# Optimization experiments

Hardware: AMD Instinct MI355X
Metric: run time of the kernel (lower is better)

Reference implementation:

```python
"""Hybrid conditioned decoder trunk: DEPTH layers of (parallel-head-group token mixing + PEER channel mixing).

Inputs:
  x               (BATCH, SEQ, D_MODEL)  residual stream
  c               (BATCH, D_MODEL)       per-sequence conditioning vector
  rel_bias        (N_BUCKETS, N_Q_HEADS) T5 relative-position bias table, shared by all layers
  per-layer parameters stacked on a leading DEPTH axis (see setup_inputs)
Output:
  (BATCH, SEQ, D_MODEL)

Each layer:
  h   = RMSNorm(x) * (1 + scale1) + shift1                       (adaLN from c)
  P   = h @ W_in, columns split into head groups of three mixers:
        A: short gated conv      y = B * conv3(C * h_c)
        B: sliding-window GQA (window 128) + QK-norm + T5 bias + per-head sinks
        C: chunked spatial gating y = u * (tril(W_s) LN(v) + b) inside 128-position chunks
  x   = x + gate1 * (concat_g RMSNorm_g(y_g) @ W_out)
  h2  = RMSNorm(x) * (1 + scale2) + shift2
  x   = x + gate2 * PEER(h2)   (product-key retrieval over 128^2 single-neuron experts)
"""
import math
import jax, jax.numpy as jnp
from jax import lax
import numpy as np

D_MODEL = 1024
BATCH = 8
SEQ = 4096
DEPTH = 4

D_MIX = D_MODEL
HEAD_DIM = 64
N_Q_HEADS = 8
N_KV_HEADS = 2
GQA_GROUP = N_Q_HEADS // N_KV_HEADS
D_ATTN = N_Q_HEADS * HEAD_DIM
D_KV = N_KV_HEADS * HEAD_DIM
WINDOW = 128
ATT_BLOCK = 128
N_BUCKETS = 32
MAX_DISTANCE = 128
D_CONV = D_MIX // 4
CONV_WIDTH = 3
D_SGU = D_MIX // 4
SGU_GROUPS = 4
SGU_GROUP_DIM = D_SGU // SGU_GROUPS
SGU_CHUNK = 128
IN_SPLITS = (D_ATTN, D_KV, D_KV, D_CONV, D_CONV, D_CONV, D_SGU, D_SGU)
D_IN = D_ATTN + 2 * D_KV + 3 * D_CONV + 2 * D_SGU
PEER_HEADS = 8
PEER_TOPK = 16
N_KEYS = 128
N_EXPERTS = N_KEYS * N_KEYS
PEER_QDIM = 256
PEER_HALF = PEER_QDIM // 2
PEER_TOKEN_BLOCK = 128
EPS = 1e-6
NEG_INF = -1e30


def rms_norm(x, g):
    xf = x.astype(jnp.float32)
    y = xf * lax.rsqrt(jnp.mean(xf * xf, axis=-1, keepdims=True) + EPS)
    return (y * g.astype(jnp.float32)).astype(x.dtype)


def t5_causal_bucket(dist):
    max_exact = N_BUCKETS // 2
    d = jnp.maximum(dist, 0)
    log_ratio = jnp.log(jnp.maximum(d, 1).astype(jnp.float32) / max_exact) / math.log(MAX_DISTANCE / max_exact)
    large = max_exact + (log_ratio * (N_BUCKETS - max_exact)).astype(jnp.int32)
    large = jnp.minimum(large, N_BUCKETS - 1)
    return jnp.where(d < max_exact, d, large)


def sliding_window_attention(q, k, v, sink, rel_bias):
    B, S = q.shape[0], q.shape[1]
    nb = S // ATT_BLOCK
    qb = q.reshape(B, nb, ATT_BLOCK, N_KV_HEADS, GQA_GROUP, HEAD_DIM)
    kb = k.reshape(B, nb, ATT_BLOCK, N_KV_HEADS, HEAD_DIM)
    vb = v.reshape(B, nb, ATT_BLOCK, N_KV_HEADS, HEAD_DIM)

    def with_prev(t):
        prev = jnp.pad(t[:, :-1], ((0, 0), (1, 0), (0, 0), (0, 0), (0, 0)))
        return jnp.concatenate([prev, t], axis=2)

    kw, vw = with_prev(kb), with_prev(vb)
    logits = jnp.einsum('bnqkgd,bnskd->bnkgqs', qb, kw,
                        preferred_element_type=jnp.float32) * (HEAD_DIM ** -0.5)
    q_idx = jnp.arange(ATT_BLOCK)[:, None]
    s_idx = jnp.arange(2 * ATT_BLOCK)[None, :]
    dist = q_idx + ATT_BLOCK - s_idx
    in_window = (dist >= 0) & (dist < WINDOW)
    blk = jnp.arange(nb)[:, None, None]
    key_exists = (blk * ATT_BLOCK + s_idx[None] - ATT_BLOCK) >= 0
    mask = in_window[None] & key_exists
    bias = rel_bias.astype(jnp.float32)[t5_causal_bucket(dist)]
    bias = bias.transpose(2, 0, 1).reshape(N_KV_HEADS, GQA_GROUP, ATT_BLOCK, 2 * ATT_BLOCK)
    logits = jnp.where(mask[None, :, None, None], logits + bias, NEG_INF)
    sink_l = sink.astype(jnp.float32).reshape(1, 1, N_KV_HEADS, GQA_GROUP, 1, 1)
    m = jnp.maximum(jnp.max(logits, axis=-1, keepdims=True), sink_l)
    p = jnp.exp(logits - m)
    p = p / (jnp.sum(p, axis=-1, keepdims=True) + jnp.exp(sink_l - m))
    out = jnp.einsum('bnkgqs,bnskd->bnqkgd', p.astype(v.dtype), vw)
    return out.reshape(B, S, D_ATTN)


def short_conv_mixer(b_gate, c_gate, h, conv_w):
    S = h.shape[1]
    z = c_gate * h
    zp = jnp.pad(z, ((0, 0), (CONV_WIDTH - 1, 0), (0, 0)))
    conv = zp[:, 0:S] * conv_w[0]
    for j in range(1, CONV_WIDTH):
        conv = conv + zp[:, j:j + S] * conv_w[j]
    return b_gate * conv


def chunked_spatial_gating(u, v, w_s, b_s):
    B, S = u.shape[0], u.shape[1]
    nc = S // SGU_CHUNK
    vf = v.astype(jnp.float32).reshape(B, S, SGU_GROUPS, SGU_GROUP_DIM)
    mu = jnp.mean(vf, axis=-1, keepdims=True)
    var = jnp.mean(jnp.square(vf - mu), axis=-1, keepdims=True)
    vn = ((vf - mu) * lax.rsqrt(var + EPS)).astype(v.dtype)
    vn = vn.reshape(B, nc, SGU_CHUNK, SGU_GROUPS, SGU_GROUP_DIM)
    causal = jnp.tril(jnp.ones((SGU_CHUNK, SGU_CHUNK), dtype=w_s.dtype))
    w = w_s * causal[None]
    mixed = jnp.einsum('gts,bnsgc->bntgc', w, vn) + b_s.T[None, None, :, :, None]
    return u * mixed.reshape(B, S, D_SGU)


def peer_ffn(h, w_pq, sub_keys, expert_down, expert_up):
    B, S, D = h.shape
    tokens = h.reshape(-1, PEER_TOKEN_BLOCK, D)

    def block(t):
        T = t.shape[0]
        q = (t @ w_pq).reshape(T, PEER_HEADS, 2, PEER_HALF)
        s = jnp.einsum('thpk,hpnk->thpn', q, sub_keys, preferred_element_type=jnp.float32)
        top_s, top_i = lax.top_k(s, PEER_TOPK)
        cand_s = top_s[:, :, 0, :, None] + top_s[:, :, 1, None, :]
        cand_i = top_i[:, :, 0, :, None] * N_KEYS + top_i[:, :, 1, None, :]
        best_s, best_pos = lax.top_k(cand_s.reshape(T, PEER_HEADS, PEER_TOPK * PEER_TOPK), PEER_TOPK)
        experts = jnp.take_along_axis(cand_i.reshape(T, PEER_HEADS, PEER_TOPK * PEER_TOPK), best_pos, axis=-1)
        gate = jax.nn.softmax(best_s, axis=-1)
        u = expert_down[experts]
        act = jax.nn.gelu(jnp.einsum('td,thkd->thk', t, u, preferred_element_type=jnp.float32),
                          approximate=False)
        wgt = (gate * act).astype(t.dtype)
        vv = expert_up[experts]
        return jnp.einsum('thk,thkd->td', wgt, vv)

    return lax.map(block, tokens).reshape(B, S, D)


def hybrid_layer(x, c_act, rel_bias, w_ada, b_ada, norm1_g, norm2_g, w_in, q_norm_g, k_norm_g,
                 attn_sink, conv_w, sgu_w, sgu_b, out_norm_g, w_out, peer_wq, peer_sub_keys,
                 peer_down, peer_up):
    B, S = x.shape[0], x.shape[1]
    mod = (c_act @ w_ada + b_ada)[:, None, :]
    sh1, sc1, g1, sh2, sc2, g2 = jnp.split(mod, 6, axis=-1)
    h = rms_norm(x, norm1_g) * (1 + sc1) + sh1
    proj = h @ w_in
    split_pts = [int(i) for i in np.cumsum(IN_SPLITS)[:-1]]
    q, k, v, cb, cc, ch, su, sv = jnp.split(proj, split_pts, axis=-1)
    q = rms_norm(q.reshape(B, S, N_Q_HEADS, HEAD_DIM), q_norm_g)
    k = rms_norm(k.reshape(B, S, N_KV_HEADS, HEAD_DIM), k_norm_g)
    v = v.reshape(B, S, N_KV_HEADS, HEAD_DIM)
    y_attn = sliding_window_attention(q, k, v, attn_sink, rel_bias)
    y_conv = short_conv_mixer(cb, cc, ch, conv_w)
    y_sgu = chunked_spatial_gating(su, sv, sgu_w, sgu_b)
    ga, gc, gs = jnp.split(out_norm_g, [D_ATTN, D_ATTN + D_CONV])
    merged = jnp.concatenate([rms_norm(y_attn, ga), rms_norm(y_conv, gc), rms_norm(y_sgu, gs)], axis=-1)
    x = x + g1 * (merged @ w_out)
    h2 = rms_norm(x, norm2_g) * (1 + sc2) + sh2
    x = x + g2 * peer_ffn(h2, peer_wq, peer_sub_keys, peer_down, peer_up)
    return x


def setup_inputs(seed: int = 0) -> dict:
    key = jax.random.key(seed)
    ks = jax.random.split(key, 20)
    f32 = jnp.float32
    nrm = lambda k, shape, s: jax.random.normal(k, shape, f32) * s
    return {
        "x": nrm(ks[0], (BATCH, SEQ, D_MODEL), 1.0),
        "c": nrm(ks[1], (BATCH, D_MODEL), 1.0),
        "rel_bias": nrm(ks[2], (N_BUCKETS, N_Q_HEADS), 0.5),
        "w_ada": nrm(ks[3], (DEPTH, D_MODEL, 6 * D_MODEL), 0.5 * D_MODEL ** -0.5),
        "b_ada": nrm(ks[4], (DEPTH, 6 * D_MODEL), 0.02),
        "norm1_g": 1.0 + nrm(ks[5], (DEPTH, D_MODEL), 0.02),
        "norm2_g": 1.0 + nrm(ks[6], (DEPTH, D_MODEL), 0.02),
        "w_in": nrm(ks[7], (DEPTH, D_MODEL, D_IN), D_MODEL ** -0.5),
        "q_norm_g": 1.0 + nrm(ks[8], (DEPTH, HEAD_DIM), 0.02),
        "k_norm_g": 1.0 + nrm(ks[9], (DEPTH, HEAD_DIM), 0.02),
        "attn_sink": nrm(ks[10], (DEPTH, N_Q_HEADS), 0.5),
        "conv_w": nrm(ks[11], (DEPTH, CONV_WIDTH, D_CONV), CONV_WIDTH ** -0.5),
        "sgu_w": nrm(ks[12], (DEPTH, SGU_GROUPS, SGU_CHUNK, SGU_CHUNK), SGU_CHUNK ** -0.5),
        "sgu_b": 1.0 + nrm(ks[13], (DEPTH, SGU_GROUPS, SGU_CHUNK), 0.02),
        "out_norm_g": 1.0 + nrm(ks[14], (DEPTH, D_MIX), 0.02),
        "w_out": nrm(ks[15], (DEPTH, D_MIX, D_MODEL), D_MIX ** -0.5),
        "peer_wq": nrm(ks[16], (DEPTH, D_MODEL, PEER_HEADS * PEER_QDIM), D_MODEL ** -0.5),
        "peer_sub_keys": nrm(ks[17], (DEPTH, PEER_HEADS, 2, N_KEYS, PEER_HALF), PEER_HALF ** -0.5),
        "peer_down": nrm(ks[18], (DEPTH, N_EXPERTS, D_MODEL), D_MODEL ** -0.5),
        "peer_up": nrm(ks[19], (DEPTH, N_EXPERTS, D_MODEL), 0.5 * PEER_HEADS ** -0.5),
    }


def reference(x, c, rel_bias, w_ada, b_ada, norm1_g, norm2_g, w_in, q_norm_g, k_norm_g, attn_sink,
              conv_w, sgu_w, sgu_b, out_norm_g, w_out, peer_wq, peer_sub_keys, peer_down, peer_up):
    c_act = jax.nn.silu(c)
    for l in range(DEPTH):
        x = hybrid_layer(x, c_act, rel_bias, w_ada[l], b_ada[l], norm1_g[l], norm2_g[l], w_in[l],
                         q_norm_g[l], k_norm_g[l], attn_sink[l], conv_w[l], sgu_w[l], sgu_b[l],
                         out_norm_g[l], w_out[l], peer_wq[l], peer_sub_keys[l], peer_down[l], peer_up[l])
    return x
```

## Files before the change

kernel.hip:

```cpp
#include <hip/hip_runtime.h>
#include <cstdio>
#include <cstdint>
#include <hip/hip_cooperative_groups.h>
namespace cg = cooperative_groups;


namespace op {
#define DI __device__ __forceinline__
typedef unsigned short bf16_t;
typedef short bf16x8 __attribute__((ext_vector_type(8)));
typedef float f32x16 __attribute__((ext_vector_type(16)));
typedef float f32x2 __attribute__((ext_vector_type(2)));
typedef unsigned u32x4 __attribute__((ext_vector_type(4)));
typedef unsigned u32x2 __attribute__((ext_vector_type(2)));
typedef __bf16 bf16v2 __attribute__((ext_vector_type(2)));
constexpr int D = 1024, NB = 8, S = 4096, DEPTH = 4, T = NB * S, NTILE = T / 128;
constexpr float EPS = 1e-6f;
constexpr int PL_SEID = 0, PL_SWGT = 32768, PL_END = 98304, PL_RIDX = 98304;
constexpr int LDS_EPI = 32768, LDS_SSQ = 102400, LDS_RSTD1 = 110592, LDS_BIAS = 112 * 1024, LDS_BYTES = 116 * 1024;
constexpr int REP_GEMM = 1, REP_ROUTE = 1, REP_MIX = 1, REP_NORM = 1, REP_P0 = 1;
#define MFMA32(a, b, c) __builtin_amdgcn_mfma_f32_32x32x16_bf16((a), (b), (c), 0, 0, 0)

DI unsigned pk2(float lo, float hi) { f32x2 v = {lo, hi}; return __builtin_bit_cast(unsigned, __builtin_convertvector(v, bf16v2)); }
DI int opaque_v(int x) { asm volatile("" : "+v"(x)); return x; }
DI int opaque_s(int x) { asm volatile("" : "+s"(x)); return x; }
DI int crow(int reg, int hh) { return (reg & 3) + 8 * (reg >> 2) + 4 * hh; }
DI float wave_sum(float v) {
#pragma unroll
    for (int o = 1; o < 64; o <<= 1) v += __shfl_xor(v, o);
    return v;
}

DI int col_perm(int npos, int mode) {
    if (mode == 1 && npos >= 1024 && npos < 1536) { const int q = npos - 1024, w = q >> 6, nb = (q >> 5) & 1, r = q & 31; return (nb ? 1280 : 1024) + 32 * w + r; }
    return npos;
}
DI void conv_wfrag_item(const float* __restrict__ W, int N, int KB, bf16_t* __restrict__ WF, int gid, int mode) {
    const int l = gid & 63, kb = (gid >> 6) % KB, nbt = (gid >> 6) / KB, r = l & 31, hh = l >> 5;
    const int n = col_perm(nbt * 32 + r, mode);
    const float* p = W + (size_t)(kb * 16 + 8 * hh) * N + n;
    float v[8];
#pragma unroll
    for (int j = 0; j < 8; ++j) v[j] = p[(size_t)j * N];
    u32x4 o; o.x = pk2(v[0], v[1]); o.y = pk2(v[2], v[3]); o.z = pk2(v[4], v[5]); o.w = pk2(v[6], v[7]);
    *(u32x4*)(WF + (size_t)gid * 8) = o;
}

DI void norm_to_frag(const float* __restrict__ x, const float* __restrict__ g, const float* __restrict__ sh, const float* __restrict__ sc, bf16_t* __restrict__ hA, float* rstd_lds, int tile, int tid, bool have_rstd) {
    tid = opaque_v(tid); tile = opaque_s(tile);
    const int w = tid >> 6, lane = tid & 63;
    float cg[16], cs[16], ch[16];
#pragma unroll
    for (int j = 0; j < 2; ++j)
#pragma unroll
        for (int q = 0; q < 2; ++q) {
            const int c = 512 * j + 8 * lane + 4 * q;
            const float4 a = *(const float4*)(g + c), b = *(const float4*)(sc + c), d = *(const float4*)(sh + c);
            cg[8 * j + 4 * q] = a.x * (1.f + b.x); cg[8 * j + 4 * q + 1] = a.y * (1.f + b.y); cg[8 * j + 4 * q + 2] = a.z * (1.f + b.z); cg[8 * j + 4 * q + 3] = a.w * (1.f + b.w);
            ch[8 * j + 4 * q] = d.x; ch[8 * j + 4 * q + 1] = d.y; ch[8 * j + 4 * q + 2] = d.z; ch[8 * j + 4 * q + 3] = d.w;
            cs[8 * j + 4 * q] = 0.f; cs[8 * j + 4 * q + 1] = 0.f; cs[8 * j + 4 * q + 2] = 0.f; cs[8 * j + 4 * q + 3] = 0.f;
        }
    (void)cs;
#pragma unroll 4
    for (int rr = 0; rr < 16; ++rr) {
        const int row = w * 16 + rr;
        const float* xr = x + ((size_t)tile * 128 + row) * D + 8 * lane;
        float v[16];
#pragma unroll
        for (int j = 0; j < 2; ++j)
#pragma unroll
            for (int q = 0; q < 2; ++q) { const float4 a = *(const float4*)(xr + 512 * j + 4 * q); v[8 * j + 4 * q] = a.x; v[8 * j + 4 * q + 1] = a.y; v[8 * j + 4 * q + 2] = a.z; v[8 * j + 4 * q + 3] = a.w; }
        float r;
        if (have_rstd) r = rstd_lds[row];
        else {
            float ss = 0.f;
#pragma unroll
            for (int e = 0; e < 16; ++e) ss += v[e] * v[e];
            r = rsqrtf(wave_sum(ss) * (1.f / D) + EPS);
        }
        bf16_t* orow = hA + ((size_t)tile * 128 + row) * D + 8 * lane;
#pragma unroll
        for (int j = 0; j < 2; ++j) {
            u32x4 o;
            o.x = pk2(v[8 * j] * r * cg[8 * j] + ch[8 * j], v[8 * j + 1] * r * cg[8 * j + 1] + ch[8 * j + 1]);
            o.y = pk2(v[8 * j + 2] * r * cg[8 * j + 2] + ch[8 * j + 2], v[8 * j + 3] * r * cg[8 * j + 3] + ch[8 * j + 3]);
            o.z = pk2(v[8 * j + 4] * r * cg[8 * j + 4] + ch[8 * j + 4], v[8 * j + 5] * r * cg[8 * j + 5] + ch[8 * j + 5]);
            o.w = pk2(v[8 * j + 6] * r * cg[8 * j + 6] + ch[8 * j + 6], v[8 * j + 7] * r * cg[8 * j + 7] + ch[8 * j + 7]);
            *(u32x4*)(orow + 512 * j) = o;
        }
    }
}

template <int ORIENT>
DI void kloop(f32x16 (&acc)[4][2], const bf16_t* __restrict__ At, const bf16_t* __restrict__ W0, const bf16_t* __restrict__ W1, char* lds, int tid, int lane) {
    tid = opaque_v(tid); lane = opaque_v(lane);
#pragma unroll
    for (int mb = 0; mb < 4; ++mb)
#pragma unroll
        for (int nb = 0; nb < 2; ++nb)
#pragma unroll
            for (int i = 0; i < 16; ++i) acc[mb][nb][i] = 0.f;
    {
// ... 500 lines not shown
#pragma unroll
    for (int mb = 0; mb < 4; ++mb)
#pragma unroll
        for (int nb = 0; nb < 2; ++nb)
#pragma unroll
            for (int q = 0; q < 8; ++q) lds_su[((mb * 2 + nb) * 8 + q) * 64 + lane] = pk2(acc[mb][nb][2 * q], acc[mb][nb][2 * q + 1]);
}
DI void epi_sv(f32x16 (&acc)[4][2], const bf16_t* __restrict__ SWF  , const float* __restrict__ bs_g, const unsigned* lds_su, bf16_t* __restrict__ dst, int lane) {
    lane = opaque_v(lane);
    const int r5 = lane & 31, hh = lane >> 5;
    bf16x8 vb[4][2][2];
#pragma unroll
    for (int mb = 0; mb < 4; ++mb) {
#pragma unroll
        for (int i = 0; i < 16; ++i) {
            float s1 = acc[mb][0][i] + acc[mb][1][i];
#pragma unroll
            for (int o = 1; o < 32; o <<= 1) s1 += __shfl_xor(s1, o);
            const float mu = s1 * (1.f / 64.f);
            const float d0 = acc[mb][0][i] - mu, d1 = acc[mb][1][i] - mu;
            float s2 = d0 * d0 + d1 * d1;
#pragma unroll
            for (int o = 1; o < 32; o <<= 1) s2 += __shfl_xor(s2, o);
            const float r = rsqrtf(s2 * (1.f / 64.f) + EPS);
            acc[mb][0][i] = d0 * r; acc[mb][1][i] = d1 * r;
        }
#pragma unroll
        for (int s = 0; s < 2; ++s)
#pragma unroll
            for (int nb = 0; nb < 2; ++nb) {
                const f32x16& a = acc[mb][nb];
                u32x4 o; o.x = pk2(a[8 * s], a[8 * s + 1]); o.y = pk2(a[8 * s + 2], a[8 * s + 3]); o.z = pk2(a[8 * s + 4], a[8 * s + 5]); o.w = pk2(a[8 * s + 6], a[8 * s + 7]);
                vb[mb][s][nb] = __builtin_bit_cast(bf16x8, o);
            }
    }
#pragma unroll
    for (int tb = 0; tb < 4; ++tb) {
        f32x16 y[2];
#pragma unroll
        for (int nb = 0; nb < 2; ++nb)
#pragma unroll
            for (int i = 0; i < 16; ++i) y[nb][i] = 0.f;
#pragma unroll
        for (int kt = 0; kt <= tb; ++kt)
#pragma unroll
            for (int s = 0; s < 2; ++s) {
                const bf16x8 wa = *(const bf16x8*)(SWF + ((unsigned)(((tb * 4 + kt) * 2 + s) * 64 + lane)) * 8);
                y[0] = MFMA32(wa, vb[kt][s][0], y[0]);
                y[1] = MFMA32(wa, vb[kt][s][1], y[1]);
            }
#pragma unroll
        for (int nb = 0; nb < 2; ++nb)
#pragma unroll
            for (int q = 0; q < 8; ++q) {
                const unsigned su2 = lds_su[((tb * 2 + nb) * 8 + q) * 64 + lane];
                const int i0 = 2 * q, i1 = 2 * q + 1;
                const int t0 = tb * 32 + (i0 & 3) + 8 * (i0 >> 2) + 4 * hh, t1 = tb * 32 + (i1 & 3) + 8 * (i1 >> 2) + 4 * hh;
                const float v0 = (y[nb][i0] + bs_g[t0]) * __uint_as_float(su2 << 16), v1 = (y[nb][i1] + bs_g[t1]) * __uint_as_float(su2 & 0xffff0000u);
                const unsigned pk = pk2(v0, v1);
                dst[(unsigned)(t0 * 256 + nb * 32 + r5)] = (bf16_t)(pk & 0xffffu);
                dst[(unsigned)(t1 * 256 + nb * 32 + r5)] = (bf16_t)(pk >> 16);
            }
    }
}

DI void conv_sguw_item(const float* __restrict__ W, bf16_t* __restrict__ SWF, int gid) {
    const int lane = gid & 63, s = (gid >> 6) & 1, kt = (gid >> 7) & 3, tb = (gid >> 9) & 3, g = gid >> 11;
    const int r = lane & 31, hh = lane >> 5, t = tb * 32 + r;
    const float* p = W + ((size_t)g * 128 + t) * 128;
    float v[8];
#pragma unroll
    for (int j = 0; j < 8; ++j) { const int sp = kt * 32 + 16 * s + 8 * (j >> 2) + 4 * hh + (j & 3); v[j] = sp <= t ? p[sp] : 0.f; }
    u32x4 o; o.x = pk2(v[0], v[1]); o.y = pk2(v[2], v[3]); o.z = pk2(v[4], v[5]); o.w = pk2(v[6], v[7]);
    *(u32x4*)(SWF + (size_t)gid * 8) = o;
}

DI int t5_bucket(int d) {
    if (d < 16) return d;
    const float lr = logf((float)d / 16.f) / logf(8.f);
    const int large = 16 + (int)(lr * 16.f);
    return large < 31 ? large : 31;
}

DI void attn_tile(const bf16_t* __restrict__ QF, const bf16_t* __restrict__ KF2, const bf16_t* __restrict__ VF, const float* bias_lds, const float* __restrict__ sink, bf16_t* __restrict__ OR, int tile, int tid) {
    tid = opaque_v(tid); tile = opaque_s(tile);
    const int lane = tid & 63, w = __builtin_amdgcn_readfirstlane(tid >> 6), r5 = lane & 31, hh = lane >> 5;
    const bool has_prev = (tile & 31) != 0;
    for (int task = w; task < 32; task += 8) {
        const int qh = task >> 2, qt = task & 3, kvh = qh >> 2;
        bf16x8 bq[4];
#pragma unroll
        for (int ks = 0; ks < 4; ++ks) bq[ks] = *(const bf16x8*)(QF + ((unsigned)((((tile * 8 + qh) * 4 + ks) * 4 + qt) * 64 + lane)) * 8);
        f32x16 sc[5];
#pragma unroll
        for (int grp = 0; grp < 2; ++grp) {
            bf16x8 kf[3][4];
#pragma unroll
            for (int jq = 0; jq < 3; ++jq) if (grp * 3 + jq < 5) {
                const int jj = grp * 3 + jq, j = qt + jj, st = (j >= 4 || !has_prev) ? tile : tile - 1, kt = j & 3;
#pragma unroll
                for (int ks = 0; ks < 4; ++ks) kf[jq][ks] = *(const bf16x8*)(KF2 + ((unsigned)((((st * 2 + kvh) * 4 + ks) * 4 + kt) * 64 + lane)) * 8);
            }
#pragma unroll
            for (int jq = 0; jq < 3; ++jq) if (grp * 3 + jq < 5) {
                const int jj = grp * 3 + jq;
#pragma unroll
                for (int i = 0; i < 16; ++i) sc[jj][i] = 0.f;
#pragma unroll
                for (int ks = 0; ks < 4; ++ks) sc[jj] = MFMA32(kf[jq][ks], bq[ks], sc[jj]);
            }
            __builtin_amdgcn_sched_barrier(0);
        }
        bf16x8 vf[5][2][2];
#pragma unroll
        for (int jj = 0; jj < 2; ++jj) {
            const int j = qt + jj, st = (j >= 4 || !has_prev) ? tile : tile - 1, kt = j & 3;
#pragma unroll
            for (int s2 = 0; s2 < 2; ++s2)
#pragma unroll
                for (int dt = 0; dt < 2; ++dt) vf[jj][s2][dt] = *(const bf16x8*)(VF + ((unsigned)(((((st * 2 + kvh) * 2 + dt) * 4 + kt) * 2 + s2) * 64 + lane)) * 8);
        }
        const float* bl = bias_lds + qh * 128;
        float m = -1e30f;
#pragma unroll
        for (int jj = 0; jj < 5; ++jj) {
            const bool ex = (qt + jj >= 4) || has_prev;
#pragma unroll
            for (int i = 0; i < 16; ++i) {
                const int cr = (i & 3) + 8 * (i >> 2) + 4 * hh;
                const int dist = 128 + r5 - 32 * jj - cr;
                const bool valid = ex && dist >= 0 && dist < 128;
                const float v = valid ? sc[jj][i] + bl[dist & 127] : -1e30f;
                sc[jj][i] = v; m = fmaxf(m, v);
            }
        }
        m = fmaxf(m, __shfl_xor(m, 32));
        const float sk = sink[qh];
        m = fmaxf(m, sk);
        float l = 0.f;
#pragma unroll
        for (int jj = 0; jj < 5; ++jj)
#pragma unroll
            for (int i = 0; i < 16; ++i) { const float p = __expf(sc[jj][i] - m); sc[jj][i] = p; l += p; }
        l += __shfl_xor(l, 32);
        l += __expf(sk - m);
        const float rl = 1.f / l;
        f32x16 o[2];
#pragma unroll
        for (int dt = 0; dt < 2; ++dt)
#pragma unroll
            for (int i = 0; i < 16; ++i) o[dt][i] = 0.f;
        __builtin_amdgcn_sched_barrier(0);
#pragma unroll
        for (int jj = 2; jj < 5; ++jj) {
            const int j = qt + jj, st = (j >= 4 || !has_prev) ? tile : tile - 1, kt = j & 3;
#pragma unroll
            for (int s2 = 0; s2 < 2; ++s2)
#pragma unroll
                for (int dt = 0; dt < 2; ++dt) vf[jj][s2][dt] = *(const bf16x8*)(VF + ((unsigned)(((((st * 2 + kvh) * 2 + dt) * 4 + kt) * 2 + s2) * 64 + lane)) * 8);
        }
#pragma unroll
        for (int jj = 0; jj < 5; ++jj) {
#pragma unroll
            for (int s = 0; s < 2; ++s) {
                const f32x16& a = sc[jj];
                u32x4 pp; pp.x = pk2(a[8 * s], a[8 * s + 1]); pp.y = pk2(a[8 * s + 2], a[8 * s + 3]); pp.z = pk2(a[8 * s + 4], a[8 * s + 5]); pp.w = pk2(a[8 * s + 6], a[8 * s + 7]);
                const bf16x8 pb = __builtin_bit_cast(bf16x8, pp);
#pragma unroll
                for (int dt = 0; dt < 2; ++dt) o[dt] = MFMA32(vf[jj][s][dt], pb, o[dt]);
            }
        }
        bf16_t* orow = OR + (unsigned)((tile * 128 + qt * 32 + r5) * 512 + qh * 64 + 4 * hh);
#pragma unroll
        for (int dt = 0; dt < 2; ++dt)
#pragma unroll
            for (int gq = 0; gq < 4; ++gq) {
                u32x2 ov; ov.x = pk2(o[dt][4 * gq] * rl, o[dt][4 * gq + 1] * rl); ov.y = pk2(o[dt][4 * gq + 2] * rl, o[dt][4 * gq + 3] * rl);
                *(u32x2*)(orow + dt * 32 + 8 * gq) = ov;
            }
    }
}

DI void unpack8(const u32x4 v, float (&f)[8]) {
    f[0] = __uint_as_float(v.x << 16); f[1] = __uint_as_float(v.x & 0xffff0000u); f[2] = __uint_as_float(v.y << 16); f[3] = __uint_as_float(v.y & 0xffff0000u);
    f[4] = __uint_as_float(v.z << 16); f[5] = __uint_as_float(v.z & 0xffff0000u); f[6] = __uint_as_float(v.w << 16); f[7] = __uint_as_float(v.w & 0xffff0000u);
}
DI void merge_tile(const bf16_t* __restrict__ OR, const bf16_t* __restrict__ CBR, const bf16_t* __restrict__ ZR, const bf16_t* __restrict__ YS, const float* __restrict__ cw  , const float* __restrict__ og  ,
                   bf16_t* __restrict__ mA, int tile, int tid) {
    tid = opaque_v(tid); tile = opaque_s(tile);
    const int lane = tid & 63, w = tid >> 6;
#pragma unroll 4
    for (int rr = 0; rr < 16; ++rr) {
        const int row = w * 16 + rr, t = tile * 128 + row, pos = t & (S - 1);
        float a[8], y[8];
        unpack8(*(const u32x4*)(OR + (unsigned)(t * 512 + lane * 8)), a);
        float ssa = 0.f;
#pragma unroll
        for (int q = 0; q < 8; ++q) ssa += a[q] * a[q];
        ssa = wave_sum(ssa);
        if (lane < 32) {
            const int c0 = lane * 8;
            float cb[8], z0[8], z1[8], z2[8];
            unpack8(*(const u32x4*)(CBR + (unsigned)(t * 256 + c0)), cb);
            unpack8(*(const u32x4*)(ZR + (unsigned)(t * 256 + c0)), z2);
            if (pos >= 1) unpack8(*(const u32x4*)(ZR + (unsigned)((t - 1) * 256 + c0)), z1); else { _Pragma("unroll") for (int q = 0; q < 8; ++q) z1[q] = 0.f; }
            if (pos >= 2) unpack8(*(const u32x4*)(ZR + (unsigned)((t - 2) * 256 + c0)), z0); else { _Pragma("unroll") for (int q = 0; q < 8; ++q) z0[q] = 0.f; }
#pragma unroll
            for (int q = 0; q < 8; ++q) y[q] = cb[q] * (cw[c0 + q] * z0[q] + cw[256 + c0 + q] * z1[q] + cw[512 + c0 + q] * z2[q]);
        } else {
            unpack8(*(const u32x4*)(YS + (unsigned)(t * 256 + (lane - 32) * 8)), y);
        }
        float ssy = 0.f;
#pragma unroll
        for (int q = 0; q < 8; ++q) ssy += y[q] * y[q];
#pragma unroll
        for (int o = 1; o < 32; o <<= 1) ssy += __shfl_xor(ssy, o);
        const float ra = rsqrtf(ssa * (1.f / 512.f) + EPS), ry = rsqrtf(ssy * (1.f / 256.f) + EPS);
        const int mb = row >> 5, r5 = row & 31;
        {
            const float4 g0 = *(const float4*)(og + lane * 8), g1 = *(const float4*)(og + lane * 8 + 4);
            u32x4 o; o.x = pk2(a[0] * ra * g0.x, a[1] * ra * g0.y); o.y = pk2(a[2] * ra * g0.z, a[3] * ra * g0.w); o.z = pk2(a[4] * ra * g1.x, a[5] * ra * g1.y); o.w = pk2(a[6] * ra * g1.z, a[7] * ra * g1.w);
            const int c8 = lane;
            (void)c8;
            *(u32x4*)(mA + (unsigned)(t * 1024 + lane * 8)) = o;
        }
        {
            const float4 g0 = *(const float4*)(og + 512 + lane * 8), g1 = *(const float4*)(og + 512 + lane * 8 + 4);
            u32x4 o; o.x = pk2(y[0] * ry * g0.x, y[1] * ry * g0.y); o.y = pk2(y[2] * ry * g0.z, y[3] * ry * g0.w); o.z = pk2(y[4] * ry * g1.x, y[5] * ry * g1.y); o.w = pk2(y[6] * ry * g1.z, y[7] * ry * g1.w);
            const int c8 = 64 + lane;
            (void)c8;
            *(u32x4*)(mA + (unsigned)(t * 1024 + 512 + lane * 8)) = o;
        }
    }
}

struct InProjOut { bf16_t *QF, *KF2, *VF, *CBR, *ZR, *YS; };
DI void inproj_tile(const bf16_t* __restrict__ At, const bf16_t* __restrict__ WF, const float* __restrict__ qg, const float* __restrict__ kg, const bf16_t* __restrict__ SWF, const float* __restrict__ sgu_b,
                    const InProjOut& O, char* lds, int tile, int tid) {
    tid = opaque_v(tid); tile = opaque_s(tile);
    const int lane = tid & 63, w = __builtin_amdgcn_readfirstlane(tid >> 6);
    f32x16 acc[4][2];
    {
        const int nbt0 = w * 2;
        kloop<1>(acc, At, WF + (size_t)nbt0 * 32768, WF + (size_t)(nbt0 + 1) * 32768, lds, tid, lane);
        epi_qk(acc, qg, 0.125f, O.QF + (size_t)(tile * 8 + w) * 8192, lane);
    }
    {
        const int nbt0 = 16 + w * 2;
        if (w == 2 || w == 3) {
            kloop<0>(acc, At, WF + (size_t)nbt0 * 32768, WF + (size_t)(nbt0 + 1) * 32768, lds, tid, lane);
            epi_v(acc, O.VF + (size_t)(tile * 2 + (w - 2)) * 8192, lane);
        } else {
            kloop<1>(acc, At, WF + (size_t)nbt0 * 32768, WF + (size_t)(nbt0 + 1) * 32768, lds, tid, lane);
            if (w < 2) epi_qk(acc, kg, 1.f, O.KF2 + (size_t)(tile * 2 + w) * 8192, lane);
            else epi_row(acc, O.CBR + (size_t)tile * 128 * 256 + (w - 4) * 64, 256, lane);
        }
    }
    {
        const int nbt0 = 32 + w * 2;
        kloop<1>(acc, At, WF + (size_t)nbt0 * 32768, WF + (size_t)(nbt0 + 1) * 32768, lds, tid, lane);
        epi_z(acc, O.ZR + (size_t)tile * 128 * 256 + w * 32, lane);
    }
    {
        const int nbt0 = 48 + w * 2;
        kloop<0>(acc, At, WF + (size_t)nbt0 * 32768, WF + (size_t)(nbt0 + 1) * 32768, lds, tid, lane);
        unsigned* lds_su = (unsigned*)lds;
        if (w < 4) epi_su_park(acc, lds_su + w * 4096, lane);
        __syncthreads();
        if (w >= 4) epi_sv(acc, SWF + (size_t)(w - 4) * 16384, sgu_b + (w - 4) * 128, lds_su + (w - 4) * 4096, O.YS + (size_t)tile * 128 * 256 + (w - 4) * 64, lane);
        __syncthreads();
    }
}


struct Params {
    const float *x, *c, *rel_bias, *w_ada, *b_ada, *norm1_g, *norm2_g, *w_in, *q_norm_g, *k_norm_g, *attn_sink, *conv_w, *sgu_w, *sgu_b, *out_norm_g, *w_out, *peer_wq, *peer_sub_keys, *peer_down, *peer_up;
    float* out;
    char* ws;
};
constexpr size_t MiB = 1u << 20;
constexpr size_t WS_MOD = 0;
constexpr size_t WS_MODP = 1 * MiB;
constexpr size_t WS_WIN = 13 * MiB;
constexpr size_t WS_WOUT = 29 * MiB;
constexpr size_t WS_WPQ = 37 * MiB;
constexpr size_t WS_KEYS = 53 * MiB;
constexpr size_t WS_SWF = 55 * MiB;
constexpr size_t WS_SC = 56 * MiB;
constexpr size_t WS_TB = 57 * MiB;
constexpr size_t WS_HA = 185 * MiB;
constexpr size_t WS_QF = 249 * MiB;
constexpr size_t WS_KF2 = 602 * MiB;
constexpr size_t WS_VF = 634 * MiB;
constexpr size_t WS_ZR = 666 * MiB;
constexpr size_t WS_CBR = 345 * MiB;
constexpr size_t WS_YS = 361 * MiB;
constexpr size_t WS_OR = 377 * MiB;
constexpr size_t WS_QPF = 409 * MiB;
constexpr size_t WS_RIDX = 537 * MiB;
constexpr size_t WS_RGATE = 553 * MiB;
constexpr size_t WS_SEID = 569 * MiB;
constexpr size_t WS_SWGT = 585 * MiB;
constexpr size_t WS_OFFS = 601 * MiB;
constexpr size_t WS_FLAGS = 601 * MiB + 512 * 1024;
constexpr size_t WS_END = 730 * MiB;
static_assert(PL_END <= LDS_RSTD1, "expert-phase lists overlap persistent LDS state");

__global__ __launch_bounds__(512) void hybrid_fwd(Params P) {
    extern __shared__ __attribute__((aligned(16))) char lds[];
    cg::grid_group grid = cg::this_grid();
    const int tid = threadIdx.x, lane = tid & 63, w = __builtin_amdgcn_readfirstlane(tid >> 6);
// ... 14 lines not shown
    {
        float* ca = (float*)lds;
        if (tid == 0) for (int tile = bid; tile < NTILE; tile += nblk) __hip_atomic_store(flags + tile, 0u, __ATOMIC_RELAXED, __HIP_MEMORY_SCOPE_AGENT);
        for (int i = tid; i < 8192; i += 512) { const float v = P.c[i]; ca[i] = v / (1.f + __expf(-v)); }
        for (int i = tid; i < 1024; i += 512) bias_lds[i] = P.rel_bias[t5_bucket(i & 127) * 8 + (i >> 7)];
        __syncthreads();
        for (int it = bid; it < 768; it += nblk) {
            const int jc = it % 12, l = (it / 12) & 3, ks = it / 48;
            const int j = jc * 512 + tid;
            const float* wp = P.w_ada + ((size_t)l * 1024 + ks * 64) * 6144 + j;
            float acc[8];
#pragma unroll
            for (int b = 0; b < 8; ++b) acc[b] = 0.f;
#pragma unroll 4
            for (int i = 0; i < 64; ++i) {
                const float wv = wp[(size_t)i * 6144];
#pragma unroll
                for (int b = 0; b < 8; ++b) acc[b] += ca[b * 1024 + ks * 64 + i] * wv;
            }
#pragma unroll
            for (int b = 0; b < 8; ++b) modp[((size_t)(ks * 4 + l) * 8 + b) * 6144 + j] = acc[b];
        }
        const int gthreads = nblk * 512, gtid = bid * 512 + tid;
        for (int rep = 0; rep < REP_P0; ++rep)
        for (int l = 0; l < DEPTH; ++l) {
            for (int g = gtid; g < 64 * 64 * 64; g += gthreads) conv_wfrag_item(P.w_in + (size_t)l * 1024 * 2048, 2048, 64, WinF + (size_t)l * 2097152, g, 1);
            for (int g = gtid; g < 32 * 64 * 64; g += gthreads) conv_wfrag_item(P.w_out + (size_t)l * 1024 * 1024, 1024, 64, WoutF + (size_t)l * 1048576, g, 0);
            for (int g = gtid; g < 64 * 64 * 64; g += gthreads) conv_wfrag_item(P.peer_wq + (size_t)l * 1024 * 2048, 2048, 64, WpqF + (size_t)l * 2097152, g, 0);
            for (int g = gtid; g < 32768; g += gthreads) conv_keys_item(P.peer_sub_keys + (size_t)l * 262144, KeysF + (size_t)l * 262144, g);
            for (int g = gtid; g < 8192; g += gthreads) conv_sguw_item(P.sgu_w + (size_t)l * 65536, SWF + (size_t)l * 65536, g);
        }
        const int gwaves = nblk * 8, gw = bid * 8 + w;
        for (int rep = 0; rep < REP_P0; ++rep)
        for (int r = gw; r < DEPTH * 16384 * 2; r += gwaves) {
            const int which = r & 1, le = r >> 1;
            conv_table_row((which ? P.peer_up : P.peer_down) + (size_t)le * D, (which ? TBu : TBd) + (size_t)le * 512, SC + (size_t)le * 2 + which, lane, which == 0);
        }
    }
    grid.sync();
    for (int tile = bid; tile < NTILE; tile += nblk) {
        const int b = tile >> 5;
        for (int l = 0; l < DEPTH; ++l)
            for (int j = tid; j < 6144; j += 512) {
                float v = P.b_ada[l * 6144 + j];
#pragma unroll
                for (int ks = 0; ks < 16; ++ks) v += modp[((size_t)(ks * 4 + l) * 8 + b) * 6144 + j];
                mod[((size_t)l * 8 + b) * 6144 + j] = v;
            }
    }
    __syncthreads();

    for (int l = 0; l < DEPTH; ++l) {
        const float* xin = l == 0 ? P.x : P.out;
        InProjOut IO;
        IO.QF = (bf16_t*)(ws + WS_QF); IO.KF2 = (bf16_t*)(ws + WS_KF2 + (size_t)l * 8 * MiB); IO.VF = (bf16_t*)(ws + WS_VF + (size_t)l * 8 * MiB);
        IO.CBR = (bf16_t*)(ws + WS_CBR); IO.ZR = (bf16_t*)(ws + WS_ZR + (size_t)l * 16 * MiB); IO.YS = (bf16_t*)(ws + WS_YS);
        for (int tile = bid; tile < NTILE; tile += nblk) {
            const float* mb_ = mod + ((size_t)l * 8 + (tile >> 5)) * 6144;
            const bool have1 = l > 0 && nblk == NTILE;
            if (have1) { if (tid < 128) ((float*)lds)[tid] = ((const float*)(lds + LDS_RSTD1))[tid]; __syncthreads(); }
            norm_to_frag(xin, P.norm1_g + l * D, mb_ + 0, mb_ + 1024, hA, (float*)lds, tile, tid, have1);
            __syncthreads();
            for (int rep = 0; rep < REP_GEMM; ++rep) inproj_tile(hA + (size_t)tile * 131072, WinF + (size_t)l * 2097152, P.q_norm_g + l * 64, P.k_norm_g + l * 64, SWF + (size_t)l * 65536, P.sgu_b + l * 512, IO, lds, tile, tid);
            asm volatile("s_waitcnt vmcnt(0)" ::: "memory");
            __syncthreads();
            if (tid == 0) {
                __builtin_amdgcn_fence(__ATOMIC_RELEASE, "agent");
                asm volatile("s_waitcnt vmcnt(0)" ::: "memory");
                __hip_atomic_store(flags + tile, (unsigned)(l + 1), __ATOMIC_RELAXED, __HIP_MEMORY_SCOPE_AGENT);
            }
        }
        for (int tile = bid; tile < NTILE; tile += nblk) {
            const float* mb_ = mod + ((size_t)l * 8 + (tile >> 5)) * 6144;
            if ((tile & 31) != 0) {
                if (tid == 0) {
                    unsigned spins = 0;
                    while (__hip_atomic_load(flags + tile - 1, __ATOMIC_RELAXED, __HIP_MEMORY_SCOPE_AGENT) < (unsigned)(l + 1) && ++spins < (1u << 24)) __builtin_amdgcn_s_sleep(2);
                    __builtin_amdgcn_fence(__ATOMIC_ACQUIRE, "agent");
                    asm volatile("s_waitcnt vmcnt(0)" ::: "memory");
                }
                __syncthreads();
            }
            for (int rep = 0; rep < REP_MIX; ++rep) {
            attn_tile(IO.QF, IO.KF2, IO.VF, bias_lds, P.attn_sink + l * 8, OR, tile, tid);
            __syncthreads();
            merge_tile(OR, IO.CBR, IO.ZR, IO.YS, P.conv_w + l * 768, P.out_norm_g + l * D, hA, tile, tid);
            __syncthreads();
            }
            {
                const bf16_t* At = hA + (size_t)tile * 131072;
                const bf16_t* WF = WoutF + (size_t)l * 1048576;
                for (int pass = 0; pass < 2; ++pass) {
                    f32x16 acc[4][2];
                    const int nbt0 = pass * 16 + w * 2;
                    kloop<0>(acc, At, WF + (size_t)nbt0 * 32768, WF + (size_t)(nbt0 + 1) * 32768, lds, tid, lane);
                    epi_resid(acc, xin, P.out, mb_ + 2048, (float*)(lds + LDS_EPI) + w * 2176, (float*)(lds + LDS_SSQ) + (pass * 8 + w) * 128, tile, pass * 512 + w * 64, lane);
                }
            }
            __syncthreads();
            if (tid < 128) { const float* sq = (const float*)(lds + LDS_SSQ); float ssum = 0.f;
#pragma unroll
                for (int c = 0; c < 16; ++c) ssum += sq[c * 128 + tid];
                ((float*)lds)[tid] = rsqrtf(ssum * (1.f / D) + EPS); }
            __syncthreads();
            norm_to_frag(P.out, P.norm2_g + l * D, mb_ + 3072, mb_ + 4096, hA, (float*)lds, tile, tid, true);
            __syncthreads();
            {
                const bf16_t* At = hA + (size_t)tile * 131072;
                const bf16_t* WF = WpqF + (size_t)l * 2097152;
                for (int rep = 0; rep < REP_GEMM; ++rep)
                for (int pass = 0; pass < 4; ++pass) {
                    f32x16 acc[4][2];
                    const int nbt0 = pass * 16 + w * 2;
                    kloop<1>(acc, At, WF + (size_t)nbt0 * 32768, WF + (size_t)(nbt0 + 1) * 32768, lds, tid, lane);
                    epi_qpf(acc, QPF, tile, nbt0, lane);
                }
            }
            __syncthreads();
            for (int rep = 0; rep < REP_ROUTE; ++rep) { route_tile(QPF, KeysF + (size_t)l * 262144, lds, (unsigned char*)lds + PL_RIDX, tile, tid); __syncthreads(); }
            peer_down_wave(hA, lds, TBd + (size_t)l * 16384 * 512, SC + (size_t)l * 32768, tile, w, lane);
            __syncthreads();
            peer_up_wave(lds, TBu + (size_t)l * 16384 * 512, mb_ + 5120, P.out, tile, w, lane);
            __syncthreads();
        }
    }
}
}

extern "C" void kernel_launch(void* const* d_in, const int* in_sizes, int n_in, void* d_out, int out_size, void* d_ws, size_t ws_size, hipStream_t stream) {
    using namespace op;
    static int grid_blocks = 0;
    if (!grid_blocks) {
        int dev = 0, cus = 0, per_cu = 0;
        (void)hipGetDevice(&dev);
        (void)hipDeviceGetAttribute(&cus, hipDeviceAttributeMultiprocessorCount, dev);
        (void)hipFuncSetAttribute((const void*)hybrid_fwd, hipFuncAttributeMaxDynamicSharedMemorySize, LDS_BYTES);
        (void)hipOccupancyMaxActiveBlocksPerMultiprocessor(&per_cu, (const void*)hybrid_fwd, 512, LDS_BYTES);
        if (per_cu < 1) per_cu = 1;
        grid_blocks = cus * per_cu;
        if (grid_blocks > NTILE) grid_blocks = NTILE;
        if (ws_size < WS_END) { fprintf(stderr, "kernel_launch: workspace too small (%zu < %zu)\n", ws_size, (size_t)WS_END); grid_blocks = -1; }
    }
    if (grid_blocks < 0) return;
    Params p{};
    p.x = (const float*)d_in[0]; p.c = (const float*)d_in[1]; p.rel_bias = (const float*)d_in[2]; p.w_ada = (const float*)d_in[3]; p.b_ada = (const float*)d_in[4];
    p.norm1_g = (const float*)d_in[5]; p.norm2_g = (const float*)d_in[6]; p.w_in = (const float*)d_in[7]; p.q_norm_g = (const float*)d_in[8]; p.k_norm_g = (const float*)d_in[9];
    p.attn_sink = (const float*)d_in[10]; p.conv_w = (const float*)d_in[11]; p.sgu_w = (const float*)d_in[12]; p.sgu_b = (const float*)d_in[13]; p.out_norm_g = (const float*)d_in[14];
    p.w_out = (const float*)d_in[15]; p.peer_wq = (const float*)d_in[16]; p.peer_sub_keys = (const float*)d_in[17]; p.peer_down = (const float*)d_in[18]; p.peer_up = (const float*)d_in[19];
    p.out = (float*)d_out; p.ws = (char*)d_ws;
    void* args[] = {&p};
    hipError_t e = hipLaunchCooperativeKernel((const void*)hybrid_fwd, dim3(grid_blocks), dim3(512), args, LDS_BYTES, stream);
    if (e != hipSuccess) fprintf(stderr, "kernel_launch: cooperative launch failed: %s (grid %d)\n", hipGetErrorString(e), grid_blocks);
}
```

Baseline: 4.771 ms.

## Stage attention K/V window in LDS and hoist merge-tile weights into registers

Attention now cooperatively loads the K and V fragments for the current and previous tile into LDS once per tile, so the eight waves reuse them instead of each re-reading them from global memory per query task. LDS is grown to 132 KiB and the bias table is moved up to make room. In merge_tile the conv weights and output-norm gains are loaded into registers once instead of every row, and the conv branch is made branchless across all lanes. The price is higher LDS use, which may cut occupancy, and an extra barrier per tile, plus redundant YS/ZR loads on lanes whose results are discarded.

```diff
diff --git a/kernel.hip b/kernel.hip
--- a/kernel.hip
+++ b/kernel.hip
@@ -17,7 +17,7 @@
 constexpr int D = 1024, NB = 8, S = 4096, DEPTH = 4, T = NB * S, NTILE = T / 128;
 constexpr float EPS = 1e-6f;
 constexpr int PL_SEID = 0, PL_SWGT = 32768, PL_END = 98304, PL_RIDX = 98304;
-constexpr int LDS_EPI = 32768, LDS_SSQ = 102400, LDS_RSTD1 = 110592, LDS_BIAS = 112 * 1024, LDS_BYTES = 116 * 1024;
+constexpr int LDS_EPI = 32768, LDS_SSQ = 102400, LDS_RSTD1 = 110592, LDS_BIAS = 128 * 1024, LDS_BYTES = 132 * 1024;
 constexpr int REP_GEMM = 1, REP_ROUTE = 1, REP_MIX = 1, REP_NORM = 1, REP_P0 = 1;
 #define MFMA32(a, b, c) __builtin_amdgcn_mfma_f32_32x32x16_bf16((a), (b), (c), 0, 0, 0)
 
@@ -684,10 +684,28 @@
     return large < 31 ? large : 31;
 }
 
-DI void attn_tile(const bf16_t* __restrict__ QF, const bf16_t* __restrict__ KF2, const bf16_t* __restrict__ VF, const float* bias_lds, const float* __restrict__ sink, bf16_t* __restrict__ OR, int tile, int tid) {
+DI void attn_tile(const bf16_t* __restrict__ QF, const bf16_t* __restrict__ KF2, const bf16_t* __restrict__ VF, char* lds, const float* bias_lds, const float* __restrict__ sink, bf16_t* __restrict__ OR, int tile, int tid) {
     tid = opaque_v(tid); tile = opaque_s(tile);
     const int lane = tid & 63, w = __builtin_amdgcn_readfirstlane(tid >> 6), r5 = lane & 31, hh = lane >> 5;
     const bool has_prev = (tile & 31) != 0;
+    {
+        u32x4 tmp[16];
+#pragma unroll
+        for (int i = 0; i < 16; ++i) {
+            const int blk = w * 16 + i;
+            const int isv = blk >> 6, bb = blk & 63;
+            const bf16_t* src;
+            if (!isv) { const int kvh = bb >> 5, ks = (bb >> 3) & 3, wt = bb & 7, st = (wt >= 4 || !has_prev) ? tile : tile - 1;
+                src = KF2 + ((unsigned)((((st * 2 + kvh) * 4 + ks) * 4 + (wt & 3)) * 64 + lane)) * 8; }
+            else { const int kvh = bb >> 5, dt = (bb >> 4) & 1, wt = (bb >> 1) & 7, s2 = bb & 1, st = (wt >= 4 || !has_prev) ? tile : tile - 1;
+                src = VF + ((unsigned)(((((st * 2 + kvh) * 2 + dt) * 4 + (wt & 3)) * 2 + s2) * 64 + lane)) * 8; }
+            tmp[i] = *(const u32x4*)src;
+        }
+#pragma unroll
+        for (int i = 0; i < 16; ++i) *(u32x4*)(lds + (w * 16 + i) * 1024 + lane * 16) = tmp[i];
+    }
+    __syncthreads();
+    const char* ldsK = lds, *ldsV = lds + 65536;
     for (int task = w; task < 32; task += 8) {
         const int qh = task >> 2, qt = task & 3, kvh = qh >> 2;
         bf16x8 bq[4];
@@ -695,32 +713,14 @@
         for (int ks = 0; ks < 4; ++ks) bq[ks] = *(const bf16x8*)(QF + ((unsigned)((((tile * 8 + qh) * 4 + ks) * 4 + qt) * 64 + lane)) * 8);
         f32x16 sc[5];
 #pragma unroll
-        for (int grp = 0; grp < 2; ++grp) {
-            bf16x8 kf[3][4];
-#pragma unroll
-            for (int jq = 0; jq < 3; ++jq) if (grp * 3 + jq < 5) {
-                const int jj = grp * 3 + jq, j = qt + jj, st = (j >= 4 || !has_prev) ? tile : tile - 1, kt = j & 3;
-#pragma unroll
-                for (int ks = 0; ks < 4; ++ks) kf[jq][ks] = *(const bf16x8*)(KF2 + ((unsigned)((((st * 2 + kvh) * 4 + ks) * 4 + kt) * 64 + lane)) * 8);
-            }
-#pragma unroll
-            for (int jq = 0; jq < 3; ++jq) if (grp * 3 + jq < 5) {
-                const int jj = grp * 3 + jq;
-#pragma unroll
-                for (int i = 0; i < 16; ++i) sc[jj][i] = 0.f;
-#pragma unroll
-                for (int ks = 0; ks < 4; ++ks) sc[jj] = MFMA32(kf[jq][ks], bq[ks], sc[jj]);
-            }
-            __builtin_amdgcn_sched_barrier(0);
-        }
-        bf16x8 vf[5][2][2];
-#pragma unroll
-        for (int jj = 0; jj < 2; ++jj) {
-            const int j = qt + jj, st = (j >= 4 || !has_prev) ? tile : tile - 1, kt = j & 3;
-#pragma unroll
-            for (int s2 = 0; s2 < 2; ++s2)
-#pragma unroll
-                for (int dt = 0; dt < 2; ++dt) vf[jj][s2][dt] = *(const bf16x8*)(VF + ((unsigned)(((((st * 2 + kvh) * 2 + dt) * 4 + kt) * 2 + s2) * 64 + lane)) * 8);
+        for (int jj = 0; jj < 5; ++jj) {
+#pragma unroll
+            for (int i = 0; i < 16; ++i) sc[jj][i] = 0.f;
+#pragma unroll
+            for (int ks = 0; ks < 4; ++ks) {
+                const bf16x8 kf = *(const bf16x8*)(ldsK + ((kvh * 4 + ks) * 8 + qt + jj) * 1024 + lane * 16);
+                sc[jj] = MFMA32(kf, bq[ks], sc[jj]);
+            }
         }
         const float* bl = bias_lds + qh * 128;
         float m = -1e30f;
@@ -732,7 +732,9 @@
                 const int cr = (i & 3) + 8 * (i >> 2) + 4 * hh;
                 const int dist = 128 + r5 - 32 * jj - cr;
                 const bool valid = ex && dist >= 0 && dist < 128;
-                const float v = valid ? sc[jj][i] + bl[dist & 127] : -1e30f;
+                float bv = bl[dist & 127];
+                asm volatile("" : "+v"(bv));
+                const float v = valid ? sc[jj][i] + bv : -1e30f;
                 sc[jj][i] = v; m = fmaxf(m, v);
             }
         }
@@ -752,15 +754,6 @@
         for (int dt = 0; dt < 2; ++dt)
 #pragma unroll
             for (int i = 0; i < 16; ++i) o[dt][i] = 0.f;
-        __builtin_amdgcn_sched_barrier(0);
-#pragma unroll
-        for (int jj = 2; jj < 5; ++jj) {
-            const int j = qt + jj, st = (j >= 4 || !has_prev) ? tile : tile - 1, kt = j & 3;
-#pragma unroll
-            for (int s2 = 0; s2 < 2; ++s2)
-#pragma unroll
-                for (int dt = 0; dt < 2; ++dt) vf[jj][s2][dt] = *(const bf16x8*)(VF + ((unsigned)(((((st * 2 + kvh) * 2 + dt) * 4 + kt) * 2 + s2) * 64 + lane)) * 8);
-        }
 #pragma unroll
         for (int jj = 0; jj < 5; ++jj) {
 #pragma unroll
@@ -769,7 +762,10 @@
                 u32x4 pp; pp.x = pk2(a[8 * s], a[8 * s + 1]); pp.y = pk2(a[8 * s + 2], a[8 * s + 3]); pp.z = pk2(a[8 * s + 4], a[8 * s + 5]); pp.w = pk2(a[8 * s + 6], a[8 * s + 7]);
                 const bf16x8 pb = __builtin_bit_cast(bf16x8, pp);
 #pragma unroll
-                for (int dt = 0; dt < 2; ++dt) o[dt] = MFMA32(vf[jj][s][dt], pb, o[dt]);
+                for (int dt = 0; dt < 2; ++dt) {
+                    const bf16x8 vf = *(const bf16x8*)(ldsV + (((kvh * 2 + dt) * 8 + qt + jj) * 2 + s) * 1024 + lane * 16);
+                    o[dt] = MFMA32(vf, pb, o[dt]);
+                }
             }
         }
         bf16_t* orow = OR + (unsigned)((tile * 128 + qt * 32 + r5) * 512 + qh * 64 + 4 * hh);
@@ -791,7 +787,17 @@
                    bf16_t* __restrict__ mA, int tile, int tid) {
     tid = opaque_v(tid); tile = opaque_s(tile);
     const int lane = tid & 63, w = tid >> 6;
-#pragma unroll 4
+    float cwv[3][8], ga[8], gb[8];
+    {
+        const int c0 = (lane & 31) * 8;
+#pragma unroll
+        for (int j = 0; j < 3; ++j) { const float4 p0 = *(const float4*)(cw + j * 256 + c0), p1 = *(const float4*)(cw + j * 256 + c0 + 4);
+            cwv[j][0] = p0.x; cwv[j][1] = p0.y; cwv[j][2] = p0.z; cwv[j][3] = p0.w; cwv[j][4] = p1.x; cwv[j][5] = p1.y; cwv[j][6] = p1.z; cwv[j][7] = p1.w; }
+        const float4 a0 = *(const float4*)(og + lane * 8), a1 = *(const float4*)(og + lane * 8 + 4), b0 = *(const float4*)(og + 512 + lane * 8), b1 = *(const float4*)(og + 512 + lane * 8 + 4);
+        ga[0] = a0.x; ga[1] = a0.y; ga[2] = a0.z; ga[3] = a0.w; ga[4] = a1.x; ga[5] = a1.y; ga[6] = a1.z; ga[7] = a1.w;
+        gb[0] = b0.x; gb[1] = b0.y; gb[2] = b0.z; gb[3] = b0.w; gb[4] = b1.x; gb[5] = b1.y; gb[6] = b1.z; gb[7] = b1.w;
+    }
+#pragma unroll 8
     for (int rr = 0; rr < 16; ++rr) {
         const int row = w * 16 + rr, t = tile * 128 + row, pos = t & (S - 1);
         float a[8], y[8];
@@ -800,17 +806,21 @@
 #pragma unroll
         for (int q = 0; q < 8; ++q) ssa += a[q] * a[q];
         ssa = wave_sum(ssa);
-        if (lane < 32) {
-            const int c0 = lane * 8;
-            float cb[8], z0[8], z1[8], z2[8];
+        {
+            const int c0 = (lane & 31) * 8;
+            float cb[8], z0[8], z1[8], z2[8], ys[8];
+            const float m1 = pos >= 1 ? 1.f : 0.f, m2 = pos >= 2 ? 1.f : 0.f;
+            const int t1 = pos >= 1 ? t - 1 : t, t2 = pos >= 2 ? t - 2 : t;
             unpack8(*(const u32x4*)(CBR + (unsigned)(t * 256 + c0)), cb);
             unpack8(*(const u32x4*)(ZR + (unsigned)(t * 256 + c0)), z2);
-            if (pos >= 1) unpack8(*(const u32x4*)(ZR + (unsigned)((t - 1) * 256 + c0)), z1); else { _Pragma("unroll") for (int q = 0; q < 8; ++q) z1[q] = 0.f; }
-            if (pos >= 2) unpack8(*(const u32x4*)(ZR + (unsigned)((t - 2) * 256 + c0)), z0); else { _Pragma("unroll") for (int q = 0; q < 8; ++q) z0[q] = 0.f; }
-#pragma unroll
-            for (int q = 0; q < 8; ++q) y[q] = cb[q] * (cw[c0 + q] * z0[q] + cw[256 + c0 + q] * z1[q] + cw[512 + c0 + q] * z2[q]);
-        } else {
-            unpack8(*(const u32x4*)(YS + (unsigned)(t * 256 + (lane - 32) * 8)), y);
+            unpack8(*(const u32x4*)(ZR + (unsigned)(t1 * 256 + c0)), z1);
+            unpack8(*(const u32x4*)(ZR + (unsigned)(t2 * 256 + c0)), z0);
+            unpack8(*(const u32x4*)(YS + (unsigned)(t * 256 + c0)), ys);
+#pragma unroll
+            for (int q = 0; q < 8; ++q) {
+                const float yc = cb[q] * (cwv[0][q] * (z0[q] * m2) + cwv[1][q] * (z1[q] * m1) + cwv[2][q] * z2[q]);
+                y[q] = lane < 32 ? yc : ys[q];
+            }
         }
         float ssy = 0.f;
 #pragma unroll
@@ -820,15 +830,13 @@
         const float ra = rsqrtf(ssa * (1.f / 512.f) + EPS), ry = rsqrtf(ssy * (1.f / 256.f) + EPS);
         const int mb = row >> 5, r5 = row & 31;
         {
-            const float4 g0 = *(const float4*)(og + lane * 8), g1 = *(const float4*)(og + lane * 8 + 4);
-            u32x4 o; o.x = pk2(a[0] * ra * g0.x, a[1] * ra * g0.y); o.y = pk2(a[2] * ra * g0.z, a[3] * ra * g0.w); o.z = pk2(a[4] * ra * g1.x, a[5] * ra * g1.y); o.w = pk2(a[6] * ra * g1.z, a[7] * ra * g1.w);
+            u32x4 o; o.x = pk2(a[0] * ra * ga[0], a[1] * ra * ga[1]); o.y = pk2(a[2] * ra * ga[2], a[3] * ra * ga[3]); o.z = pk2(a[4] * ra * ga[4], a[5] * ra * ga[5]); o.w = pk2(a[6] * ra * ga[6], a[7] * ra * ga[7]);
             const int c8 = lane;
             (void)c8;
             *(u32x4*)(mA + (unsigned)(t * 1024 + lane * 8)) = o;
         }
         {
-            const float4 g0 = *(const float4*)(og + 512 + lane * 8), g1 = *(const float4*)(og + 512 + lane * 8 + 4);
-            u32x4 o; o.x = pk2(y[0] * ry * g0.x, y[1] * ry * g0.y); o.y = pk2(y[2] * ry * g0.z, y[3] * ry * g0.w); o.z = pk2(y[4] * ry * g1.x, y[5] * ry * g1.y); o.w = pk2(y[6] * ry * g1.z, y[7] * ry * g1.w);
+            u32x4 o; o.x = pk2(y[0] * ry * gb[0], y[1] * ry * gb[1]); o.y = pk2(y[2] * ry * gb[2], y[3] * ry * gb[3]); o.z = pk2(y[4] * ry * gb[4], y[5] * ry * gb[5]); o.w = pk2(y[6] * ry * gb[6], y[7] * ry * gb[7]);
             const int c8 = 64 + lane;
             (void)c8;
             *(u32x4*)(mA + (unsigned)(t * 1024 + 512 + lane * 8)) = o;
@@ -1009,7 +1017,7 @@
                 __syncthreads();
             }
             for (int rep = 0; rep < REP_MIX; ++rep) {
-            attn_tile(IO.QF, IO.KF2, IO.VF, bias_lds, P.attn_sink + l * 8, OR, tile, tid);
+            attn_tile(IO.QF, IO.KF2, IO.VF, lds, bias_lds, P.attn_sink + l * 8, OR, tile, tid);
             __syncthreads();
             merge_tile(OR, IO.CBR, IO.ZR, IO.YS, P.conv_w + l * 768, P.out_norm_g + l * D, hA, tile, tid);
             __syncthreads();
```

Result: no change. 4.737 ms (-0.7%).
